# Kernel optimization log

Measured on AMD Instinct MI355X. Metric: run time of the kernel, lower is better.

The kernel has to match this reference:

```python
import math
import jax, jax.numpy as jnp
from jax import lax

D_MODEL = 1024
BATCH = 4
SEQ = 4096
DEPTH = 2

GRID_W = 64
CTX_LEN = 256
EPS = 1e-6
F32 = jnp.float32
HEAD_DIM = 64
ROPE_BASE = 10000.0

WA_HEADS = 4
WA_KV_HEADS = 2
WA_WINDOW = 128
WA_BLOCK = 128
NA_HEADS = 4
NA_MAX_KH = 8
NA_KW = 16
NA_QBW = 16
NA_KBW = NA_QBW + NA_KW
SSM_HEADS = 8
SSM_HEAD_DIM = 64
SSM_INNER = SSM_HEADS * SSM_HEAD_DIM
SSM_GROUPS = 2
SSM_STATE = 128
SSM_CONV = 7
SSM_CHUNK = 128
D_FF = ((8 * D_MODEL + 3 * 256 - 1) // (3 * 256)) * 256

QA_COLS = WA_HEADS * HEAD_DIM
QB_COLS = NA_HEADS * HEAD_DIM
Z_COLS = SSM_INNER
Q_SIDE = QA_COLS + QB_COLS + Z_COLS
KA_COLS = WA_KV_HEADS * HEAD_DIM
KB_COLS = NA_HEADS * HEAD_DIM
XBC_COLS = SSM_INNER + 2 * SSM_GROUPS * SSM_STATE
DT_COLS = 2 * SSM_HEADS
IN_COLS = Q_SIDE + 2 * KA_COLS + 2 * KB_COLS + XBC_COLS + DT_COLS
MIX_WIDTH = QA_COLS + QB_COLS + SSM_INNER


def rms_norm(x, g):
    xf = x.astype(F32)
    y = xf * lax.rsqrt(jnp.mean(xf * xf, axis=-1, keepdims=True) + EPS)
    return (y * g.astype(F32)).astype(x.dtype)


def modulate(h, shift, scale):
    return h * (1 + scale) + shift


def split_cols(p, sizes):
    out, off = [], 0
    for s in sizes:
        out.append(p[..., off:off + s])
        off += s
    return out


def rope_2d(x, rows, cols):
    d = x.shape[-1]
    half = d // 2
    quarter = half // 2
    inv_freq = ROPE_BASE ** (-jnp.arange(quarter, dtype=F32) / quarter)
    xf = x.astype(F32)

    def rot(xp, pos):
        ang = pos.astype(F32)[:, None] * inv_freq[None, :]
        cos = jnp.cos(ang)[None, :, None, :]
        sin = jnp.sin(ang)[None, :, None, :]
        x1, x2 = xp[..., :quarter], xp[..., quarter:]
        return jnp.concatenate([x1 * cos - x2 * sin, x2 * cos + x1 * sin], axis=-1)

    return jnp.concatenate([rot(xf[..., :half], rows), rot(xf[..., half:], cols)], axis=-1).astype(x.dtype)


def window_attention(q, k, v, k_ctx, v_ctx, sink):
    b, L, H, d = q.shape
    G = k.shape[2]
    rep = H // G
    blk = WA_BLOCK
    nb = L // blk
    Lc = k_ctx.shape[1]
    scale = d ** -0.5
    qb = q.reshape(b, nb, blk, G, rep, d)

    def band(t):
        tp = jnp.pad(t, ((0, 0), (blk, blk), (0, 0), (0, 0))).reshape(b, nb + 2, blk, G, d)
        return jnp.concatenate([tp[:, 0:nb], tp[:, 1:nb + 1], tp[:, 2:nb + 2]], axis=2)

    kb, vb = band(k), band(v)
    qpos = jnp.arange(nb)[:, None] * blk + jnp.arange(blk)[None, :]
    kpos = (jnp.arange(nb)[:, None] - 1) * blk + jnp.arange(3 * blk)[None, :]
    mask = ((jnp.abs(qpos[:, :, None] - kpos[:, None, :]) <= WA_WINDOW)
            & (kpos[:, None, :] >= 0) & (kpos[:, None, :] < L))
    s_loc = jnp.einsum('bnqgrd,bnkgd->bngrqk', qb, kb).astype(F32) * scale
    s_loc = jnp.where(mask[None, :, None, None], s_loc, -jnp.inf)
    s_ctx = jnp.einsum('bnqgrd,bcgd->bngrqc', qb, k_ctx).astype(F32) * scale
    s_sink = jnp.broadcast_to(sink.astype(F32).reshape(G, rep)[None, None, :, :, None, None],
                              s_loc.shape[:-1] + (1,))
    p = jax.nn.softmax(jnp.concatenate([s_loc, s_ctx, s_sink], axis=-1), axis=-1).astype(v.dtype)
    nk = 3 * blk
    o = (jnp.einsum('bngrqk,bnkgd->bnqgrd', p[..., :nk], vb)
         + jnp.einsum('bngrqc,bcgd->bnqgrd', p[..., nk:nk + Lc], v_ctx))
    return o.reshape(b, L, H * d)


def context_attention(q, k, v, sink):
    b, Lc, H, d = q.shape
    G = k.shape[2]
    rep = H // G
    qg = q.reshape(b, Lc, G, rep, d)
    s = jnp.einsum('bqgrd,bkgd->bgrqk', qg, k).astype(F32) * d ** -0.5
    if sink is not None:
        s_sink = jnp.broadcast_to(sink.astype(F32).reshape(G, rep)[None, :, :, None, None], s.shape[:-1] + (1,))
        s = jnp.concatenate([s, s_sink], axis=-1)
    p = jax.nn.softmax(s, axis=-1)[..., :Lc].astype(v.dtype)
    o = jnp.einsum('bgrqk,bkgd->bqgrd', p, v)
    return o.reshape(b, Lc, H * d)


def neighbourhood_attention(q, k, v, k_ctx, v_ctx, rpb, grid_rows):
    b, L, H, d = q.shape
    kh = min(NA_MAX_KH, grid_rows)
    ncb = GRID_W // NA_QBW
    scale = d ** -0.5
    r = jnp.arange(grid_rows)
    row_idx = jnp.clip(r - kh // 2, 0, grid_rows - kh)[:, None] + jnp.arange(kh)[None, :]
    cb = jnp.arange(ncb)
    col_idx = jnp.clip(cb * NA_QBW - NA_KW // 2, 0, GRID_W - NA_KBW)[:, None] + jnp.arange(NA_KBW)[None, :]
    qcol = cb[:, None] * NA_QBW + jnp.arange(NA_QBW)[None, :]
    cstart = jnp.clip(qcol - NA_KW // 2, 0, GRID_W - NA_KW)
    cmask = (col_idx[:, None, :] >= cstart[:, :, None]) & (col_idx[:, None, :] < cstart[:, :, None] + NA_KW)
    dy = row_idx - r[:, None] + (NA_MAX_KH - 1)
    dx = jnp.clip(col_idx[:, None, :] - qcol[:, :, None], -(NA_KW - 1), NA_KW - 1) + (NA_KW - 1)
    bias = rpb.astype(F32)[:, dy[:, None, None, :, None], dx[None, :, :, None, :]]
    bias = jnp.moveaxis(bias, 0, 2)
    qg = q.reshape(b, grid_rows, ncb, NA_QBW, H, d)
    kg = k.reshape(b, grid_rows, GRID_W, H, d)
    vg = v.reshape(b, grid_rows, GRID_W, H, d)
    ri = row_idx[:, None, :, None]
    ci = col_idx[None, :, None, :]
    kwin = kg[:, ri, ci]
    vwin = vg[:, ri, ci]
    s = jnp.einsum('brcqhd,brcyxhd->brchqyx', qg, kwin).astype(F32) * scale + bias[None]
    s = jnp.where(cmask[None, None, :, None, :, None, :], s, -jnp.inf)
    nloc = kh * NA_KBW
    s = s.reshape(b, grid_rows, ncb, H, NA_QBW, nloc)
    s_ctx = jnp.einsum('brcqhd,bkhd->brchqk', qg, k_ctx).astype(F32) * scale
    p = jax.nn.softmax(jnp.concatenate([s, s_ctx], axis=-1), axis=-1).astype(v.dtype)
    p_loc = p[..., :nloc].reshape(b, grid_rows, ncb, H, NA_QBW, kh, NA_KBW)
    o = (jnp.einsum('brchqyx,brcyxhd->brcqhd', p_loc, vwin)
         + jnp.einsum('brchqk,bkhd->brcqhd', p[..., nloc:], v_ctx))
    return o.reshape(b, L, H * d)


def depthwise_conv(x, w, bias):
    k = w.shape[0]
    y = lax.conv_general_dilated(x, w[:, None, :].astype(x.dtype), window_strides=(1,),
                                 padding=[(k // 2, k // 2)], dimension_numbers=('NWC', 'WIO', 'NWC'),
                                 feature_group_count=x.shape[-1])
    return y + bias


def ssm_prepare(xbc_raw, dt_raw, conv_w, conv_b, dt_bias):
    xbc = jax.nn.silu(depthwise_conv(xbc_raw, conv_w, conv_b))
    xs, bm, cm = split_cols(xbc, (SSM_INNER, SSM_GROUPS * SSM_STATE, SSM_GROUPS * SSM_STATE))
    b, L = xs.shape[:2]
    rep = SSM_HEADS // SSM_GROUPS
    xs = xs.reshape(b, L, SSM_HEADS, SSM_HEAD_DIM)
    bm = jnp.repeat(bm.reshape(b, L, SSM_GROUPS, SSM_STATE), rep, axis=2)
    cm = jnp.repeat(cm.reshape(b, L, SSM_GROUPS, SSM_STATE), rep, axis=2)
    dt = jax.nn.softplus(dt_raw.astype(F32) + dt_bias.astype(F32).reshape(2 * SSM_HEADS))
    return xs, bm, cm, dt.reshape(b, L, 2, SSM_HEADS)


def ssd_scan(x, dt, A, Bm, Cm, h0, with_output):
    b, L, H, P = x.shape
    N = Bm.shape[-1]
    Q = SSM_CHUNK
    nc = L // Q
    xc = x.astype(F32).reshape(b, nc, Q, H, P)
    dtc = dt.astype(F32).reshape(b, nc, Q, H)
    bc = Bm.astype(F32).reshape(b, nc, Q, H, N)
    cc = Cm.astype(F32).reshape(b, nc, Q, H, N)
    acum = jnp.cumsum(dtc * A, axis=2)
    decay_to_end = jnp.exp(acum[:, :, -1:, :] - acum)
    states = jnp.einsum('bcjhn,bcjh,bcjhp->bchpn', bc, decay_to_end * dtc, xc)
    chunk_decay = jnp.exp(acum[:, :, -1, :])

    def step(h, inp):
        st, dec = inp
        return h * dec[:, :, None, None] + st, h

    h_final, h_enter = lax.scan(step, h0, (jnp.moveaxis(states, 1, 0), jnp.moveaxis(chunk_decay, 1, 0)))
    if not with_output:
        return h_final
    h_enter = jnp.moveaxis(h_enter, 0, 1)
    seg = acum[:, :, :, None, :] - acum[:, :, None, :, :]
    lower = jnp.tril(jnp.ones((Q, Q), dtype=bool))
    decay_ij = jnp.exp(jnp.where(lower[None, None, :, :, None], seg, -jnp.inf))
    w = jnp.einsum('bcihn,bcjhn->bcijh', cc, bc) * decay_ij * dtc[:, :, None, :, :]
    y = (jnp.einsum('bcijh,bcjhp->bcihp', w, xc)
         + jnp.einsum('bcihn,bchpn->bcihp', cc, h_enter) * jnp.exp(acum)[..., None])
    return y.reshape(b, L, H, P), h_final


def ssd_bidir(xs, bm, cm, dt, A, h0_f, h0_b, with_output):
    rev = lambda t: jnp.flip(t, axis=1)
    fwd = ssd_scan(xs, dt[:, :, 0], A[0], bm, cm, h0_f, with_output)
    bwd = ssd_scan(rev(xs), rev(dt[:, :, 1]), A[1], rev(bm), rev(cm), h0_b, with_output)
    if not with_output:
        return fwd, bwd
    (y_f, h_f), (y_b, h_b) = fwd, bwd
    return y_f + rev(y_b), h_f, h_b


def ssm_output(y, xs, z, d_skip, g):
    b, L = y.shape[:2]
    y = y + d_skip.astype(F32)[:, None] * xs.astype(F32)
    y = y.reshape(b, L, SSM_INNER) * jax.nn.silu(z.astype(F32))
    return rms_norm(y, g).astype(z.dtype)


def swiglu(h, w_in, w_out):
    gate, up = jnp.split(h @ w_in, 2, axis=-1)
    return (jax.nn.silu(gate) * up) @ w_out


def hybrid_layer(xl, xc, sc, scc, rows, cols, grid_rows, w_mod, b_mod, g_mix, w_in, wa_sink, na_rpb,
                 conv_w, conv_b, dt_bias, a_log, d_skip, ssm_g, w_out, g_ffn, w_ffn_in, w_ffn_out, ctx_out):
    D = D_MODEL
    b, L, _ = xl.shape
    Lc = xc.shape[1]
    hd = HEAD_DIM
    mod_l = sc @ w_mod + b_mod
    sh1, sc1, gt1, sh2, sc2, gt2 = [m[:, None, :] for m in jnp.split(mod_l, 6, axis=-1)]
    n_ctx_mod = 6 if ctx_out else 2
    mods_c = jnp.split(scc @ w_mod[:, :n_ctx_mod * D] + b_mod[:n_ctx_mod * D], n_ctx_mod)

    hl = modulate(rms_norm(xl, g_mix), sh1, sc1)
    hc = modulate(rms_norm(xc, g_mix), mods_c[0], mods_c[1])
    kv_sizes = (KA_COLS, KA_COLS, KB_COLS, KB_COLS, XBC_COLS, DT_COLS)
# ... rest of the reference not shown
```

## Files before the change

### kernel.hip

```cpp
#include <hip/hip_runtime.h>
#include <hip/hip_cooperative_groups.h>
#include <cstdio>
#include <cstdint>
namespace cg = cooperative_groups;

#ifndef LAUNCH_PER_PHASE
#define LAUNCH_PER_PHASE 0
#endif

typedef unsigned short bf16_t;
typedef short bf16x8 __attribute__((ext_vector_type(8)));
typedef float f32x4 __attribute__((ext_vector_type(4)));
typedef unsigned u32x4 __attribute__((ext_vector_type(4)));
typedef unsigned u32x2 __attribute__((ext_vector_type(2)));
#define DEVI __device__ __forceinline__

constexpr int T = 16384, TC = 1024, TT = T + TC;
constexpr int PW = 2816;
constexpr int NPH = 20;
constexpr float EPSN = 1e-6f;

constexpr size_t SZ_WIN = (size_t)2944 * 1024 * 2, SZ_WOUT = (size_t)1024 * 1024 * 2, SZ_WFI = (size_t)5632 * 1024 * 2, SZ_WFO = (size_t)1024 * 2816 * 2;
constexpr size_t OFF_WIN = 0;
constexpr size_t OFF_WOUT = OFF_WIN + SZ_WIN;
// ... 279 lines not shown
            PG8_LDB(B0, 0, 0); PG8_SCHED; PG8_LDA(At, 0, 0); PG8_STAGE(PG8_SA(1, 1), a1 + hstep, voffA);
            PG8_WAIT_L(8); PG8_BAR; PG8_WAIT_L(0); PG8_MMA(0, 0, At, B0); PG8_BAR; PG8_SCHED;
            PG8_LDB(B1, 0, 1); PG8_STAGE(PG8_SB(0, 0), b2, voffB);
            PG8_BAR; PG8_WAIT_L(0); PG8_MMA(0, 1, At, B1); PG8_BAR;
            PG8_LDA(At, 0, 1); PG8_STAGE(PG8_SA(0, 0), a2, voffA);
            PG8_BAR; PG8_WAIT_L(0); PG8_MMA(1, 0, At, B0); PG8_BAR; PG8_SCHED;
            PG8_STAGE(PG8_SB(0, 1), b2 + hstep, voffB);
            PG8_WAIT_V(6); PG8_BAR; PG8_MMA(1, 1, At, B1); PG8_BAR;
            PG8_LDB(B0, 1, 0); PG8_SCHED; PG8_LDA(At, 1, 0); PG8_STAGE(PG8_SA(0, 1), a2 + hstep, voffA);
            PG8_WAIT_L(8); PG8_BAR; PG8_WAIT_L(0); PG8_MMA(0, 0, At, B0); PG8_BAR; PG8_SCHED;
            PG8_LDB(B1, 1, 1); PG8_STAGE(PG8_SB(1, 0), b3, voffB);
            PG8_BAR; PG8_WAIT_L(0); PG8_MMA(0, 1, At, B1); PG8_BAR;
            PG8_LDA(At, 1, 1); PG8_STAGE(PG8_SA(1, 0), a3, voffA);
            PG8_BAR; PG8_WAIT_L(0); PG8_MMA(1, 0, At, B0); PG8_BAR; PG8_SCHED;
            PG8_STAGE(PG8_SB(1, 1), b3 + hstep, voffB);
            PG8_WAIT_V(6); PG8_BAR; PG8_MMA(1, 1, At, B1); PG8_BAR;
            }
        }
        if constexpr (ALIGN_EPI) { if (wr == 0) PG8_BAR; }
        if constexpr (!Epi::AFTER_DRAIN) { E(acc, cur, wr, wc, fr, fq); S.done(cur); }
        if (!has_next) break;
#pragma unroll
        for (int a = 0; a < 2; ++a)
#pragma unroll
            for (int b = 0; b < 2; ++b)
#pragma unroll
                for (int m = 0; m < 4; ++m)
#pragma unroll
                    for (int n = 0; n < 2; ++n) acc[a][b][m][n] = (f32x4){0.f, 0.f, 0.f, 0.f};
        cur = nxt; cA = nA; cB = nB; ++ui;
        if constexpr (ALIGN_EPI) { if (wr == 1) PG8_BAR; }
    }
    PG8_WAIT_V(0);
    if constexpr (!ALIGN_EPI) { if (wr == 0) PG8_BAR; }
    PG8_BAR;
    if constexpr (Epi::AFTER_DRAIN) { E.fused(acc, cur, wr, wc, fr, fq, lds, wid, lane); S.done(cur); }
#undef PG8_SA
#undef PG8_SB
#undef PG8_STAGE
#undef PG8_LDA
#undef PG8_LDB
#undef PG8_MMA
#undef PG8_WAIT_V
#undef PG8_WAIT_L
#undef PG8_BAR
#undef PG8_SCHED
}
}

struct EpiInProj {
  static constexpr bool PERM = false, AFTER_DRAIN = false, MIDSCALE = false;
  unsigned char* ws;
  DEVI void operator()(const f32x4 (&acc)[2][2][4][2], const pg8::Unit& u, int wr, int wc, int fr, int fq) const {
    bf16_t* PROJ = (bf16_t*)(ws + OFF_PROJ); bf16_t* VT = (bf16_t*)(ws + OFF_VT); const float* rc = (const float*)(ws + OFF_ROPE);
    const int rowb = u.pm * 256 + wr * 64 + fr;
#pragma unroll
    for (int bj = 0; bj < 2; ++bj) {
      const int cb = u.pn * 256 + bj * 128;
      const bool isv = (cb == 1152) || (cb == 1536) || (cb == 1664);
      const bool do_rope = (cb < 256) || (cb == 1024);
      const float qs = cb < 512 ? 0.125f : 1.f;
      const int vchb = (cb == 1152 ? 0 : 128 + (cb - 1536)) + 32 * wc + 4 * fq;
#pragma unroll
      for (int ai = 0; ai < 2; ++ai)
#pragma unroll
        for (int m = 0; m < 4; ++m) {
          const int row = rowb + 128 * ai + 16 * m;
          f32x4 v0 = acc[ai][bj][m][0], v1 = acc[ai][bj][m][1];
          if (isv) {
#pragma unroll
            for (int e = 0; e < 4; ++e) { VT[(unsigned)((vchb + e) * TT + row)] = (bf16_t)(cvt_pk(v0[e], 0.f) & 0xffffu); VT[(unsigned)((vchb + 16 + e) * TT + row)] = (bf16_t)(cvt_pk(v1[e], 0.f) & 0xffffu); }
          } else {
            if (do_rope && row < T) {
              const int pos = row & 4095, pp = (wc & 1) ? (pos & 63) : (pos >> 6);
              const f32x4 cs = *(const f32x4*)(rc + pp * 16 + 4 * fq), sn = *(const f32x4*)(rc + 1024 + pp * 16 + 4 * fq);
#pragma unroll
              for (int e = 0; e < 4; ++e) { const float x1 = v0[e], x2 = v1[e]; v0[e] = x1 * cs[e] - x2 * sn[e]; v1[e] = x2 * cs[e] + x1 * sn[e]; }
            }
            u32x2 o0, o1; o0.x = cvt_pk(v0[0] * qs, v0[1] * qs); o0.y = cvt_pk(v0[2] * qs, v0[3] * qs); o1.x = cvt_pk(v1[0] * qs, v1[1] * qs); o1.y = cvt_pk(v1[2] * qs, v1[3] * qs);
            bf16_t* dst = PROJ + (unsigned)(row * PW + cb + 32 * wc + 4 * fq);
            *(u32x2*)dst = o0; *(u32x2*)(dst + 16) = o1;
          }
        }
    }
  }
};
struct EpiSwiglu {
  static constexpr bool PERM = false, AFTER_DRAIN = false, MIDSCALE = false;
  unsigned char* ws;
  DEVI void operator()(const f32x4 (&acc)[2][2][4][2], const pg8::Unit& u, int wr, int wc, int fr, int fq) const {
    bf16_t* G = (bf16_t*)(ws + OFF_PROJ);
    const int rowb = u.pm * 256 + wr * 64 + fr;
#pragma unroll
    for (int bj = 0; bj < 2; ++bj)
#pragma unroll
      for (int ai = 0; ai < 2; ++ai)
#pragma unroll
        for (int m = 0; m < 4; ++m) {
          const int row = rowb + 128 * ai + 16 * m;
          float o[4];
#pragma unroll
          for (int e = 0; e < 4; ++e) o[e] = silu_f(acc[ai][bj][m][0][e]) * acc[ai][bj][m][1][e];
          u32x2 ov; ov.x = cvt_pk(o[0], o[1]); ov.y = cvt_pk(o[2], o[3]);
          *(u32x2*)(G + (unsigned)(row * 2816 + u.pn * 128 + bj * 64 + wc * 16 + 4 * fq)) = ov;
        }
  }
};
template <bool MID>
struct EpiResid {
  static constexpr bool PERM = false, AFTER_DRAIN = false, MIDSCALE = MID;
  unsigned char* ws; const float* rin_lat; const float* rin_ctx; float* rout_lat; float* rout_ctx; int layer, gate_idx;
  DEVI void midscale(f32x4 (&acc)[2][2][4][2], const pg8::Unit& u, int wr, int fr) const {
    const float* ssq = (const float*)(ws + OFF_SSQ) + u.pm * 256 + wr * 64 + fr;
#pragma unroll
    for (int ai = 0; ai < 2; ++ai)
#pragma unroll
      for (int m = 0; m < 4; ++m) {
        const float rs = rsqrtf(ssq[128 * ai + 16 * m] * (1.f / 512.f) + EPSN);
#pragma unroll
        for (int bj = 0; bj < 2; ++bj) { acc[ai][bj][m][0] = acc[ai][bj][m][0] * rs; acc[ai][bj][m][1] = acc[ai][bj][m][1] * rs; }
      }
  }
  DEVI void operator()(const f32x4 (&acc)[2][2][4][2], const pg8::Unit& u, int wr, int wc, int fr, int fq) const {
    const bool lat = u.pm < T / 256;
    const int mr = lat ? (u.pm >> 4) : 4;
    const float* gpb = (const float*)(ws + OFF_MODS) + (size_t)(layer * 5 + mr) * 6144 + gate_idx * 1024;
    const float* rinb = lat ? rin_lat : rin_ctx; float* routb = lat ? rout_lat : rout_ctx;
    const int col0 = u.pn * 256 + wc * 32 + 4 * fq;
    const unsigned off0 = (unsigned)(((lat ? u.pm : u.pm - T / 256) * 256 + wr * 64 + fr) * 1024 + col0);
#pragma unroll
    for (int bj = 0; bj < 2; ++bj)
#pragma unroll
      for (int n = 0; n < 2; ++n) {
        const f32x4 gv = *(const f32x4*)(gpb + col0 + 128 * bj + 16 * n);
#pragma unroll
        for (int ai = 0; ai < 2; ++ai)
#pragma unroll
          for (int m = 0; m < 4; ++m) {
            const unsigned off = off0 + (unsigned)((128 * ai + 16 * m) * 1024 + 128 * bj + 16 * n);
            const f32x4 rv = *(const f32x4*)(rinb + off);
            f32x4 o;
#pragma unroll
            for (int e = 0; e < 4; ++e) o[e] = rv[e] + gv[e] * acc[ai][bj][m][n][e];
            *(f32x4*)(routb + off) = o;
          }
      }
  }
};
constexpr int MODE_INPROJ = 0, MODE_RESID = 1, MODE_SWIGLU = 2;
template <int MODE, bool ASCALE>
DEVI void gemm_phase(const Params& P, int layer) {
  constexpr int K = (MODE == MODE_RESID && !ASCALE) ? 2816 : 1024;
  constexpr int N = MODE == MODE_INPROJ ? 2816 : (MODE == MODE_SWIGLU ? 5632 : 1024);
  const int M = (MODE == MODE_INPROJ || layer == 0) ? TT : T;
  const bf16_t* A = (const bf16_t*)(P.ws + ((MODE == MODE_RESID && !ASCALE) ? OFF_PROJ : OFF_H));
  const bf16_t* Wt = (const bf16_t*)(P.ws + (MODE == MODE_INPROJ ? OFF_WIN : MODE == MODE_SWIGLU ? OFF_WFI : ASCALE ? OFF_WOUT : OFF_WFO));
  pg8::Gemm g{A, Wt, M, N, K}; pg8::StaticOrder S; S.init(M, N, (int)gridDim.x, (int)blockIdx.x);
  PG8_LAS unsigned char* lds = (PG8_LAS unsigned char*)smem;
  if constexpr (MODE == MODE_INPROJ) {
    EpiInProj E{P.ws};
    pg8::gemm_phase<EpiInProj, pg8::StaticOrder, true, true>(lds, g, S, E);
    const int lane = threadIdx.x & 63, r = lane & 15, q = lane >> 4;
    const bf16_t* Wd = Wt + (size_t)(2816 + r) * 1024 + 8 * q;
    float* DTb = (float*)(P.ws + OFF_DT);
    for (int tile = blockIdx.x * 8 + (threadIdx.x >> 6); tile < TT / 16; tile += gridDim.x * 8) {
      const bf16_t* Ar = A + (size_t)(16 * tile + r) * 1024 + 8 * q;
      f32x4 acc = (f32x4){0.f, 0.f, 0.f, 0.f};
#pragma unroll 8
      for (int s2 = 0; s2 < 32; ++s2) acc = mfma16(*(const bf16x8*)(Ar + 32 * s2), *(const bf16x8*)(Wd + 32 * s2), acc);
#pragma unroll
      for (int e = 0; e < 4; ++e) DTb[(size_t)(16 * tile + 4 * q + e) * 16 + r] = acc[e];
    }
  } else if constexpr (MODE == MODE_SWIGLU) {
    EpiSwiglu E{P.ws};
    pg8::gemm_phase<EpiSwiglu, pg8::StaticOrder, true, true>(lds, g, S, E);
  } else {
    float* XCp = (float*)(P.ws + OFF_XC);
    EpiResid<ASCALE> E{P.ws, (ASCALE && layer == 0) ? P.x : P.out, (ASCALE && layer == 0) ? P.ctx : XCp, P.out, XCp, layer, ASCALE ? 2 : 5};
    pg8::gemm_phase<EpiResid<ASCALE>, pg8::StaticOrder, true, true>(lds, g, S, E);
  }
}

template <int KIND>
NOINL void attn_item(const Params& P, int layer, int b, int i1, int i2, int isctx_) {
  unsigned char* const smh = smem + half_id() * HSTR;
  const bool isctx = isctx_ != 0;
  constexpr int NQT = (KIND == 1) ? 1 : 2;
  const int t = tid_opq(), lane = t & 63, w = t >> 6, r = lane & 15, q = lane >> 4, r7 = r & 7;
  const bf16_t* PROJ = (const bf16_t*)(P.ws + OFF_PROJ);
  const bf16_t* VT = (const bf16_t*)(P.ws + OFF_VT);
  bf16_t* MIX = (bf16_t*)(P.ws + OFF_H);
  constexpr bool DBL = (KIND == 1);
  constexpr int VSTR = DBL ? 272 : 136;
  constexpr int VOFF = DBL ? 16384 : 8192, BUFSZ = DBL ? 33792 : 16896;
  float* rpb = (float*)(smh + 2 * BUFSZ);
  const int col0 = w == 0 ? 0 : (w == 1 ? 8 : (w == 2 ? 24 : 32));
  int qrow[NQT]; int qcol, kcol, vch, ocol, ntile; bool has_sink = false; float sinkv = 0.f;
  int r0g = 0;
  if (KIND == 0 && !isctx) {
    const int n = i1, head = i2;
#pragma unroll
    for (int qt = 0; qt < NQT; ++qt) qrow[qt] = b * 4096 + 128 * n + 32 * w + 16 * qt + r;
    qcol = head * 64; kcol = 1024 + (head >> 1) * 64; vch = (head >> 1) * 64; ocol = 512 + head * 64; ntile = 10; has_sink = true; sinkv = P.wa_sink[layer * 4 + head];
  } else if (KIND == 1) {
    const int gr = i1, h = i2;
    qrow[0] = b * 4096 + gr * 64 + 16 * w + r;
    qcol = 256 + 64 * h; kcol = 1280 + 64 * h; vch = 128 + 64 * h; ocol = 768 + 64 * h; ntile = 8;
    r0g = gr - 4 < 0 ? 0 : (gr - 4 > 56 ? 56 : gr - 4);
    __syncthreads();
    for (int e = t; e < 465; e += 256) rpb[e] = P.na_rpb[(size_t)(layer * 4 + h) * 465 + e];
  } else {
    const int qb = i1, hh = i2;
#pragma unroll
    for (int qt = 0; qt < NQT; ++qt) qrow[qt] = T + b * 256 + 128 * qb + 32 * w + 16 * qt + r;
    ntile = 4;
    if (hh < 4) { qcol = hh * 64; kcol = 1024 + (hh >> 1) * 64; vch = (hh >> 1) * 64; ocol = 512 + hh * 64; has_sink = true; sinkv = P.wa_sink[layer * 4 + hh]; }
    else { const int h = hh - 4; qcol = 256 + 64 * h; kcol = 1280 + 64 * h; vch = 128 + 64 * h; ocol = 768 + 64 * h; }
  }
  bf16x8 qf[NQT][2];
#pragma unroll
  for (int qt = 0; qt < NQT; ++qt)
#pragma unroll
    for (int s = 0; s < 2; ++s) qf[qt][s] = *(const bf16x8*)(PROJ + (size_t)qrow[qt] * PW + qcol + 32 * s + 8 * q);
  f32x4 o[4][NQT]; float mrun[NQT], lrun[NQT];
#pragma unroll
  for (int qt = 0; qt < NQT; ++qt) { mrun[qt] = -1e30f; lrun[qt] = 0.f;
#pragma unroll
    for (int dt = 0; dt < 4; ++dt) o[dt][qt] = (f32x4){0.f, 0.f, 0.f, 0.f}; }

  const int skip = (KIND == 0 && !isctx && i1 == 0) ? 2 : 0;
  const int nvalid = ntile - skip - ((KIND == 0 && !isctx && i1 == 31) ? 2 : 0);
  const int skey = t >> 2, sc0 = (t & 3) * 2;
  u32x4 pk0, pk1, pv0, pv1, pk2, pk3, pv2, pv3;
#define KV_ROW0(IDX, TI, KROW0) const int TI = (IDX) < 4 ? (IDX) : (IDX) + skip; \
    const int KROW0 = TI < 4 ? T + b * 256 + 64 * TI : (KIND == 1 ? b * 4096 + (r0g + 2 * (TI - 4)) * 64 : b * 4096 + 128 * (i1 - 1) + 64 * (TI - 4));
#define KV_LOAD(IDX) { KV_ROW0(IDX, ti_, kr0_) \
    const bf16_t* kp = PROJ + (size_t)(kr0_ + skey) * PW + kcol + sc0 * 8; pk0 = *(const u32x4*)kp; pk1 = *(const u32x4*)(kp + 8); \
    const bf16_t* vp = VT + (size_t)(vch + skey) * TT + kr0_ + sc0 * 8; pv0 = *(const u32x4*)vp; pv1 = *(const u32x4*)(vp + 8); \
    if (DBL && ti_ >= 4) { pk2 = *(const u32x4*)(kp + 64 * PW); pk3 = *(const u32x4*)(kp + 64 * PW + 8); pv2 = *(const u32x4*)(vp + 64); pv3 = *(const u32x4*)(vp + 72); } }
#define KV_STORE(IDX) { KV_ROW0(IDX, tis_, krs_) (void)krs_; unsigned char* Kw = smh + ((IDX) & 1) * BUFSZ; unsigned char* Vw = Kw + VOFF; \
    *(u32x4*)(Kw + skey * 128 + ((sc0 ^ (skey & 7)) << 4)) = pk0; *(u32x4*)(Kw + skey * 128 + (((sc0 + 1) ^ (skey & 7)) << 4)) = pk1; \
    u32x2* dst = (u32x2*)(Vw + skey * VSTR + sc0 * 16); \
    dst[0] = (u32x2){pv0.x, pv0.y}; dst[1] = (u32x2){pv0.z, pv0.w}; dst[2] = (u32x2){pv1.x, pv1.y}; dst[3] = (u32x2){pv1.z, pv1.w}; \
    if (DBL && tis_ >= 4) { \
      *(u32x4*)(Kw + (skey + 64) * 128 + ((sc0 ^ (skey & 7)) << 4)) = pk2; *(u32x4*)(Kw + (skey + 64) * 128 + (((sc0 + 1) ^ (skey & 7)) << 4)) = pk3; \
      u32x2* dst2 = (u32x2*)(Vw + skey * VSTR + 128 + sc0 * 16); \
      dst2[0] = (u32x2){pv2.x, pv2.y}; dst2[1] = (u32x2){pv2.z, pv2.w}; dst2[2] = (u32x2){pv3.x, pv3.y}; dst2[3] = (u32x2){pv3.z, pv3.w}; } }
  __syncthreads();
  KV_LOAD(0);
  KV_STORE(0);
  if (nvalid > 1) KV_LOAD(1);
  __syncthreads();
#pragma unroll 1
  for (int idx = 0; idx < nvalid; ++idx) {
    KV_ROW0(idx, ti, krow0)
    (void)krow0;
    const int kbase = 128 * (i1 - 1) + 64 * (ti - 4); const int kr = r0g + 2 * (ti - 4);
    const bool local2 = DBL && ti >= 4;
    const unsigned char* Ks = smh + (idx & 1) * BUFSZ; const unsigned char* Vs = Ks + VOFF;
    f32x4 sc[4][NQT];
#pragma unroll
    for (int kt = 0; kt < 4; ++kt) {
      const int krow = (local2 ? (kt >> 1) * 64 + col0 + 16 * (kt & 1) : 16 * kt) + r;
      const bf16x8 kf0 = *(const bf16x8*)(Ks + krow * 128 + ((q ^ r7) << 4));
      const bf16x8 kf1 = *(const bf16x8*)(Ks + krow * 128 + (((4 + q) ^ r7) << 4));
#pragma unroll
      for (int qt = 0; qt < NQT; ++qt) { sc[kt][qt] = mfma16(kf0, qf[qt][0], (f32x4){0.f, 0.f, 0.f, 0.f}); sc[kt][qt] = mfma16(kf1, qf[qt][1], sc[kt][qt]); }
    }
    if (ti >= 4) {
      if (KIND == 0) {
#pragma unroll
        for (int qt = 0; qt < NQT; ++qt) { const int qpos = 128 * i1 + 32 * w + 16 * qt + r;
#pragma unroll
          for (int kt = 0; kt < 4; ++kt)
#pragma unroll
            for (int e = 0; e < 4; ++e) { const int d = qpos - (kbase + 16 * kt + 4 * q + e); if (d > 128 || d < -128) sc[kt][qt][e] = -1e30f; } }
      } else if (KIND == 1) {
        const int qc = 16 * w + r; const int cs = qc - 8 < 0 ? 0 : (qc - 8 > 48 ? 48 : qc - 8);
#pragma unroll
        for (int kt = 0; kt < 4; ++kt) {
          const int dy = kr + (kt >> 1) - i1 + 7;
#pragma unroll
          for (int e = 0; e < 4; ++e) { const int kc = col0 + 16 * (kt & 1) + 4 * q + e; const bool ok = (kc >= cs) && (kc < cs + 16);
            int dx = kc - qc + 15; dx = dx < 0 ? 0 : (dx > 30 ? 30 : dx);
            sc[kt][0][e] = ok ? sc[kt][0][e] + rpb[dy * 31 + dx] : -1e30f; }
        }
      }
    }
    bf16x8 pf[2][NQT];
#pragma unroll
    for (int qt = 0; qt < NQT; ++qt) {
      float mx = -1e30f;
#pragma unroll
      for (int kt = 0; kt < 4; ++kt)
#pragma unroll
        for (int e = 0; e < 4; ++e) mx = fmaxf(mx, sc[kt][qt][e]);
      mx = fmaxf(mx, __shfl_xor(mx, 16)); mx = fmaxf(mx, __shfl_xor(mx, 32));
      const float mn = fmaxf(mrun[qt], mx); const float alpha = __expf(mrun[qt] - mn); mrun[qt] = mn;
      float ls = 0.f;
#pragma unroll
      for (int kt = 0; kt < 4; ++kt)
#pragma unroll
        for (int e = 0; e < 4; ++e) { const float p = __expf(sc[kt][qt][e] - mn); sc[kt][qt][e] = p; ls += p; }
      lrun[qt] = lrun[qt] * alpha + ls;
#pragma unroll
      for (int dt = 0; dt < 4; ++dt) o[dt][qt] = o[dt][qt] * alpha;
#pragma unroll
      for (int s = 0; s < 2; ++s) {
        u32x4 pk; pk.x = cvt_pk(sc[2 * s][qt][0], sc[2 * s][qt][1]); pk.y = cvt_pk(sc[2 * s][qt][2], sc[2 * s][qt][3]);
        pk.z = cvt_pk(sc[2 * s + 1][qt][0], sc[2 * s + 1][qt][1]); pk.w = cvt_pk(sc[2 * s + 1][qt][2], sc[2 * s + 1][qt][3]);
        pf[s][qt] = as_bf16x8(pk);
      }
    }
#pragma unroll
    for (int s = 0; s < 2; ++s)
#pragma unroll
      for (int dt = 0; dt < 4; ++dt) {
        const int vkb = local2 ? 64 * s + col0 : 32 * s;
        const u32x2 lo = *(const u32x2*)(Vs + (16 * dt + r) * VSTR + (vkb + 4 * q) * 2);
        const u32x2 hi = *(const u32x2*)(Vs + (16 * dt + r) * VSTR + (vkb + 16 + 4 * q) * 2);
        const bf16x8 vf = as_bf16x8((u32x4){lo.x, lo.y, hi.x, hi.y});
#pragma unroll
        for (int qt = 0; qt < NQT; ++qt) o[dt][qt] = mfma16(vf, pf[s][qt], o[dt][qt]);
      }
    if (idx + 1 < nvalid) KV_STORE(idx + 1);
    __syncthreads();
    if (idx + 2 < nvalid) KV_LOAD(idx + 2);
  }
#pragma unroll
  for (int qt = 0; qt < NQT; ++qt) {
    float l = lrun[qt]; l += __shfl_xor(l, 16); l += __shfl_xor(l, 32);
    float mf = mrun[qt]; float scale;
    if (has_sink) { const float m2 = fmaxf(mf, sinkv); const float a = __expf(mf - m2); l = l * a + __expf(sinkv - m2); scale = a / l; }
    else scale = 1.f / l;
#pragma unroll
    for (int dt = 0; dt < 4; ++dt) {
      u32x2 ov; ov.x = cvt_pk(o[dt][qt][0] * scale, o[dt][qt][1] * scale); ov.y = cvt_pk(o[dt][qt][2] * scale, o[dt][qt][3] * scale);
      *(u32x2*)(MIX + (size_t)qrow[qt] * 1024 + ocol + 16 * dt + 4 * q) = ov;
    }
  }
}

DEVI void ssd_load_raw(unsigned char* raw, const bf16_t* PROJ, int rowbase, int lo, int hi, int col0) {
  for (int e = tid_opq(); e < 134 * 8; e += 256) {
    const int rr = e >> 3, ch = e & 7; const int row = rowbase - 3 + rr;
    u32x4 v = (u32x4){0u, 0u, 0u, 0u};
    if (row >= lo && row < hi) v = *(const u32x4*)(PROJ + (size_t)row * PW + col0 + ch * 8);
    *(u32x4*)(raw + rr * 128 + ch * 16) = v;
  }
}

template <bool TRANSP, bool WEIGHTED>
DEVI void ssd_conv(const unsigned char* raw, const float* cw  , const float* cb, unsigned char* out1, unsigned char* out2, const float* wt1, const float* wt2) {
  const int t_ = tid_opq(); const int c = t_ & 63, tq = t_ >> 6;
  float wj[7];
#pragma unroll
  for (int j = 0; j < 7; ++j) wj[j] = cw[j * 1024 + c];
  const float bias = cb[c];
  const bf16_t* rp = (const bf16_t*)raw + c;
  float w0 = bf2f(rp[(32 * tq + 0) * 64]), w1 = bf2f(rp[(32 * tq + 1) * 64]), w2 = bf2f(rp[(32 * tq + 2) * 64]), w3 = bf2f(rp[(32 * tq + 3) * 64]), w4 = bf2f(rp[(32 * tq + 4) * 64]), w5 = bf2f(rp[(32 * tq + 5) * 64]);
  float hold1[4], hold2[4];
#pragma unroll 1
  for (int tg = 0; tg < 8; ++tg) {
#pragma unroll
    for (int t4 = 0; t4 < 4; ++t4) {
      const int tok = 32 * tq + 4 * tg + t4;
      const float w6 = bf2f(rp[(tok + 6) * 64]);
      float v = bias + wj[0] * w0 + wj[1] * w1 + wj[2] * w2 + wj[3] * w3 + wj[4] * w4 + wj[5] * w5 + wj[6] * w6;
      v = silu_f(v);
      w0 = w1; w1 = w2; w2 = w3; w3 = w4; w4 = w5; w5 = w6;
      if (TRANSP) {
        hold1[t4] = WEIGHTED ? v * wt1[tok] : v;
        if (WEIGHTED) hold2[t4] = v * wt2[tok];
        if (t4 == 3) {
          u32x2 o; o.x = cvt_pk(hold1[0], hold1[1]); o.y = cvt_pk(hold1[2], hold1[3]);
          *(u32x2*)(out1 + c * 272 + (tok - 3) * 2) = o;
          if (WEIGHTED) { u32x2 o2; o2.x = cvt_pk(hold2[0], hold2[1]); o2.y = cvt_pk(hold2[2], hold2[3]); *(u32x2*)(out2 + c * 272 + (tok - 3) * 2) = o2; }
        }
      } else {
        *(bf16_t*)(out1 + tok * 128 + (((c >> 3) ^ (tok & 7)) << 4) + (c & 7) * 2) = (bf16_t)(cvt_pk(v, 0.f) & 0xffffu);
      }
    }
  }
}

constexpr int SM_RAW = 0, SM_X1 = 17152, SM_X2 = 34560, SM_BT = 51968, SM_SMALL = 69376;
constexpr int SM_XT = 17152, SM_BN = 34560, SM_CN = 50944;

NOINL void conv_item(const Params& P, int layer, int b, int cidx, int slab) {
  unsigned char* const smh = smem + half_id() * HSTR;
  const int t = tid_opq(), c = t & 63, tq = t >> 6;
  const bf16_t* PROJ = (const bf16_t*)(P.ws + OFF_PROJ);
  bf16_t* XN = (bf16_t*)(P.ws + OFF_XN);
  int rowbase, lo, hi;
  if (cidx < 2) { lo = T + b * 256; hi = lo + 256; rowbase = lo + cidx * 128; } else { lo = b * 4096; hi = lo + 4096; rowbase = lo + (cidx - 2) * 128; }
  __syncthreads();
  ssd_load_raw(smh + SM_RAW, PROJ, rowbase, lo, hi, 1792 + slab * 64);
  __syncthreads();
  const float* cw = P.conv_w + (size_t)layer * 7 * 1024 + slab * 64 + c;
  float wj[7];
#pragma unroll
  for (int j = 0; j < 7; ++j) wj[j] = cw[j * 1024];
  const float bias = P.conv_b[layer * 1024 + slab * 64 + c];
  const bf16_t* rp = (const bf16_t*)(smh + SM_RAW) + c;
  float w0 = bf2f(rp[(32 * tq + 0) * 64]), w1 = bf2f(rp[(32 * tq + 1) * 64]), w2 = bf2f(rp[(32 * tq + 2) * 64]), w3 = bf2f(rp[(32 * tq + 3) * 64]), w4 = bf2f(rp[(32 * tq + 4) * 64]), w5 = bf2f(rp[(32 * tq + 5) * 64]);
  const bool nat = slab >= 8, tr = slab < 12;
  bf16_t* trp = slab < 8 ? (bf16_t*)(P.ws + OFF_XTX) + (size_t)(slab * 64 + c) * TT : (bf16_t*)(P.ws + OFF_XTB) + (size_t)((slab - 8) * 64 + c) * TT;
#pragma unroll 1
  for (int tg = 0; tg < 4; ++tg) {
    float hold[8];
#pragma unroll
    for (int t8 = 0; t8 < 8; ++t8) {
      const int tok = 32 * tq + 8 * tg + t8;
      const float w6 = bf2f(rp[(tok + 6) * 64]);
      float v = bias + wj[0] * w0 + wj[1] * w1 + wj[2] * w2 + wj[3] * w3 + wj[4] * w4 + wj[5] * w5 + wj[6] * w6;
      v = silu_f(v);
      w0 = w1; w1 = w2; w2 = w3; w3 = w4; w4 = w5; w5 = w6;
      hold[t8] = v;
      if (nat) XN[(size_t)(rowbase + tok) * 512 + (slab - 8) * 64 + c] = (bf16_t)(cvt_pk(v, 0.f) & 0xffffu);
    }
    if (tr) {
      u32x4 o; o.x = cvt_pk(hold[0], hold[1]); o.y = cvt_pk(hold[2], hold[3]); o.z = cvt_pk(hold[4], hold[5]); o.w = cvt_pk(hold[6], hold[7]);
      *(u32x4*)(trp + rowbase + 32 * tq + 8 * tg) = o;
    }
  }
}

NOINL void ssd_state_item(const Params& P, int layer, int b, int cidx, int h) {
  unsigned char* const smh = smem + half_id() * HSTR;
  const int t = tid_opq(), lane = t & 63, w = t >> 6, r = lane & 15, q = lane >> 4;
  const bf16_t* PROJ = (const bf16_t*)(P.ws + OFF_PROJ);
  const float* DTb = (const float*)(P.ws + OFF_DT);
  bf16_t* ST = (bf16_t*)(P.ws + OFF_ST);
  float* CD = (float*)(P.ws + OFF_CD);
  float* sm = (float*)(smh + SM_SMALL);
  int rowbase, lo, hi;
  if (cidx < 2) { lo = T + b * 256; hi = lo + 256; rowbase = lo + cidx * 128; } else { lo = b * 4096; hi = lo + 4096; rowbase = lo + (cidx - 2) * 128; }
  const int g = h >> 2;
  const float Af = -__expf(P.a_log[layer * 16 + h]), Ab = -__expf(P.a_log[layer * 16 + 8 + h]);
  __syncthreads();
  float inf_ = 0.f, inb_ = 0.f, ab_ = 0.f;
  if (t < 128) {
    const float df = softplus_f(DTb[(size_t)(rowbase + t) * 16 + h] + P.dt_bias[layer * 16 + h]);
    const float db = softplus_f(DTb[(size_t)(rowbase + t) * 16 + 8 + h] + P.dt_bias[layer * 16 + 8 + h]);
    sm[256 + t] = df; sm[384 + t] = db;
    ab_ = db * Ab; inf_ = wave_incl_scan(df * Af, lane); inb_ = wave_incl_scan(ab_, lane);
    if (lane == 63) { sm[772 + w] = inf_; sm[774 + w] = inb_; }
  }
  __syncthreads();
  if (t < 128) {
    const float acf = inf_ + (w == 1 ? sm[772] : 0.f), totf = sm[772] + sm[773];
    const float preb = inb_ - ab_ + (w == 1 ? sm[774] : 0.f), totb = sm[774] + sm[775];
    sm[512 + t] = __expf(totf - acf) * sm[256 + t];
    sm[640 + t] = __expf(preb) * sm[384 + t];
    if (t == 0) { const int seq = (b * 8 + h) * 2; CD[seq * 34 + cidx] = __expf(totf); CD[(seq + 1) * 34 + cidx] = __expf(totb); }
  }
  __syncthreads();
  {
    const bf16_t* XTX = (const bf16_t*)(P.ws + OFF_XTX);
#pragma unroll
    for (int k = 0; k < 4; ++k) {
      const int e = t + 256 * k, p = e >> 4, c16 = e & 15;
      const u32x4 v = *(const u32x4*)(XTX + (size_t)(h * 64 + p) * TT + rowbase + c16 * 8);
      const float* wf = sm + 512 + c16 * 8; const float* wb = sm + 640 + c16 * 8;
      u32x4 of, ob;
      of.x = cvt_pk(bflo(v.x) * wf[0], bfhi(v.x) * wf[1]); of.y = cvt_pk(bflo(v.y) * wf[2], bfhi(v.y) * wf[3]); of.z = cvt_pk(bflo(v.z) * wf[4], bfhi(v.z) * wf[5]); of.w = cvt_pk(bflo(v.w) * wf[6], bfhi(v.w) * wf[7]);
      ob.x = cvt_pk(bflo(v.x) * wb[0], bfhi(v.x) * wb[1]); ob.y = cvt_pk(bflo(v.y) * wb[2], bfhi(v.y) * wb[3]); ob.z = cvt_pk(bflo(v.z) * wb[4], bfhi(v.z) * wb[5]); ob.w = cvt_pk(bflo(v.w) * wb[6], bfhi(v.w) * wb[7]);
      *(u32x4*)(smh + SM_X1 + p * 272 + c16 * 16) = of; *(u32x4*)(smh + SM_X2 + p * 272 + c16 * 16) = ob;
    }
  }
#pragma unroll 1
  for (int nh = 0; nh < 2; ++nh) {
    {
      const bf16_t* XTB = (const bf16_t*)(P.ws + OFF_XTB);
#pragma unroll
      for (int k = 0; k < 4; ++k) {
        const int e = t + 256 * k, n = e >> 4, c16 = e & 15;
        *(u32x4*)(smh + SM_BT + n * 272 + c16 * 16) = *(const u32x4*)(XTB + (size_t)(g * 128 + nh * 64 + n) * TT + rowbase + c16 * 8);
      }
    }
// ... 385 lines not shown
```

Before: 1.616 ms.

## Split layer-0 context residual GEMM into split-K tiles; single-buffer attention KV LDS

Residual GEMMs in layer 0 now run the main tiled GEMM only over the latent rows. The 1024 context rows are handled by a separate split-K loop in which 8 waves each take a slice of K, write partial sums to shared memory, then reduce them and apply the gated residual. This is meant to improve load balance for the small context tail. Separately, attention KV staging moves from a double-buffered LDS ring with two-ahead prefetch to a single buffer with one-ahead register prefetch and two barriers per tile. That halves LDS use, which may raise occupancy, but it adds a synchronisation point on each tile.

```diff
diff --git a/kernel.hip b/kernel.hip
--- a/kernel.hip
+++ b/kernel.hip
@@ -455,7 +455,7 @@
 DEVI void gemm_phase(const Params& P, int layer) {
   constexpr int K = (MODE == MODE_RESID && !ASCALE) ? 2816 : 1024;
   constexpr int N = MODE == MODE_INPROJ ? 2816 : (MODE == MODE_SWIGLU ? 5632 : 1024);
-  const int M = (MODE == MODE_INPROJ || layer == 0) ? TT : T;
+  const int M = (MODE == MODE_INPROJ || (layer == 0 && MODE != MODE_RESID)) ? TT : T;
   const bf16_t* A = (const bf16_t*)(P.ws + ((MODE == MODE_RESID && !ASCALE) ? OFF_PROJ : OFF_H));
   const bf16_t* Wt = (const bf16_t*)(P.ws + (MODE == MODE_INPROJ ? OFF_WIN : MODE == MODE_SWIGLU ? OFF_WFI : ASCALE ? OFF_WOUT : OFF_WFO));
   pg8::Gemm g{A, Wt, M, N, K}; pg8::StaticOrder S; S.init(M, N, (int)gridDim.x, (int)blockIdx.x);
@@ -481,6 +481,54 @@
     float* XCp = (float*)(P.ws + OFF_XC);
     EpiResid<ASCALE> E{P.ws, (ASCALE && layer == 0) ? P.x : P.out, (ASCALE && layer == 0) ? P.ctx : XCp, P.out, XCp, layer, ASCALE ? 2 : 5};
     pg8::gemm_phase<EpiResid<ASCALE>, pg8::StaticOrder, true, true>(lds, g, S, E);
+    if (layer == 0) {
+      const int lane = threadIdx.x & 63, r = lane & 15, q = lane >> 4, w8 = threadIdx.x >> 6;
+      const float* gpb = (const float*)(P.ws + OFF_MODS) + (size_t)(layer * 5 + 4) * 6144 + (ASCALE ? 2 : 5) * 1024;
+      const float* rinb = ASCALE ? P.ctx : XCp;
+      const float* ssq = (const float*)(P.ws + OFF_SSQ) + T;
+      constexpr int PER = K / 32 / 8;
+      float* part = (float*)smem;
+      for (int tl = blockIdx.x; tl < 256; tl += gridDim.x) {
+        const int r0 = (tl >> 4) * 64, n0 = (tl & 15) * 64;
+        const bf16_t* Ar = A + (size_t)(T + r0 + r) * K + w8 * PER * 32 + 8 * q;
+        const bf16_t* Br = Wt + (size_t)(n0 + r) * K + w8 * PER * 32 + 8 * q;
+        f32x4 acc[4][4];
+#pragma unroll
+        for (int i = 0; i < 4; ++i)
+#pragma unroll
+          for (int j = 0; j < 4; ++j) acc[i][j] = (f32x4){0.f, 0.f, 0.f, 0.f};
+#pragma unroll 2
+        for (int s2 = 0; s2 < PER; ++s2) {
+          bf16x8 af[4], bfr[4];
+#pragma unroll
+          for (int i = 0; i < 4; ++i) { af[i] = *(const bf16x8*)(Ar + (size_t)(16 * i) * K + 32 * s2); bfr[i] = *(const bf16x8*)(Br + (size_t)(16 * i) * K + 32 * s2); }
+#pragma unroll
+          for (int i = 0; i < 4; ++i)
+#pragma unroll
+            for (int j = 0; j < 4; ++j) acc[i][j] = mfma16(af[i], bfr[j], acc[i][j]);
+        }
+        const bool sc = ASCALE && w8 < 4;
+#pragma unroll
+        for (int i = 0; i < 4; ++i)
+#pragma unroll
+          for (int e = 0; e < 4; ++e) {
+            const float rs = sc ? rsqrtf(ssq[r0 + 16 * i + 4 * q + e] * (1.f / 512.f) + EPSN) : 1.f;
+#pragma unroll
+            for (int j = 0; j < 4; ++j) part[w8 * 4096 + (16 * i + 4 * q + e) * 64 + 16 * j + r] = acc[i][j][e] * rs;
+          }
+        __syncthreads();
+#pragma unroll
+        for (int k = 0; k < 8; ++k) {
+          const int o = (int)threadIdx.x + 512 * k, row = o >> 6, col = o & 63;
+          float sum = 0.f;
+#pragma unroll
+          for (int pw = 0; pw < 8; ++pw) sum += part[pw * 4096 + o];
+          const unsigned off = (unsigned)((r0 + row) * 1024 + n0 + col);
+          XCp[off] = rinb[off] + gpb[n0 + col] * sum;
+        }
+        __syncthreads();
+      }
+    }
   }
 }
 
@@ -495,8 +543,7 @@
   bf16_t* MIX = (bf16_t*)(P.ws + OFF_H);
   constexpr bool DBL = (KIND == 1);
   constexpr int VSTR = DBL ? 272 : 136;
-  constexpr int VOFF = DBL ? 16384 : 8192, BUFSZ = DBL ? 33792 : 16896;
-  float* rpb = (float*)(smh + 2 * BUFSZ);
+  unsigned char* Ks = smh; unsigned char* Vs = smh + (DBL ? 16384 : 8192); float* rpb = (float*)(smh + 33792);
   const int col0 = w == 0 ? 0 : (w == 1 ? 8 : (w == 2 ? 24 : 32));
   int qrow[NQT]; int qcol, kcol, vch, ocol, ntile; bool has_sink = false; float sinkv = 0.f;
   int r0g = 0;
@@ -541,26 +588,26 @@
     const bf16_t* kp = PROJ + (size_t)(kr0_ + skey) * PW + kcol + sc0 * 8; pk0 = *(const u32x4*)kp; pk1 = *(const u32x4*)(kp + 8); \
     const bf16_t* vp = VT + (size_t)(vch + skey) * TT + kr0_ + sc0 * 8; pv0 = *(const u32x4*)vp; pv1 = *(const u32x4*)(vp + 8); \
     if (DBL && ti_ >= 4) { pk2 = *(const u32x4*)(kp + 64 * PW); pk3 = *(const u32x4*)(kp + 64 * PW + 8); pv2 = *(const u32x4*)(vp + 64); pv3 = *(const u32x4*)(vp + 72); } }
-#define KV_STORE(IDX) { KV_ROW0(IDX, tis_, krs_) (void)krs_; unsigned char* Kw = smh + ((IDX) & 1) * BUFSZ; unsigned char* Vw = Kw + VOFF; \
-    *(u32x4*)(Kw + skey * 128 + ((sc0 ^ (skey & 7)) << 4)) = pk0; *(u32x4*)(Kw + skey * 128 + (((sc0 + 1) ^ (skey & 7)) << 4)) = pk1; \
-    u32x2* dst = (u32x2*)(Vw + skey * VSTR + sc0 * 16); \
-    dst[0] = (u32x2){pv0.x, pv0.y}; dst[1] = (u32x2){pv0.z, pv0.w}; dst[2] = (u32x2){pv1.x, pv1.y}; dst[3] = (u32x2){pv1.z, pv1.w}; \
-    if (DBL && tis_ >= 4) { \
-      *(u32x4*)(Kw + (skey + 64) * 128 + ((sc0 ^ (skey & 7)) << 4)) = pk2; *(u32x4*)(Kw + (skey + 64) * 128 + (((sc0 + 1) ^ (skey & 7)) << 4)) = pk3; \
-      u32x2* dst2 = (u32x2*)(Vw + skey * VSTR + 128 + sc0 * 16); \
-      dst2[0] = (u32x2){pv2.x, pv2.y}; dst2[1] = (u32x2){pv2.z, pv2.w}; dst2[2] = (u32x2){pv3.x, pv3.y}; dst2[3] = (u32x2){pv3.z, pv3.w}; } }
-  __syncthreads();
   KV_LOAD(0);
-  KV_STORE(0);
-  if (nvalid > 1) KV_LOAD(1);
-  __syncthreads();
 #pragma unroll 1
   for (int idx = 0; idx < nvalid; ++idx) {
     KV_ROW0(idx, ti, krow0)
     (void)krow0;
     const int kbase = 128 * (i1 - 1) + 64 * (ti - 4); const int kr = r0g + 2 * (ti - 4);
     const bool local2 = DBL && ti >= 4;
-    const unsigned char* Ks = smh + (idx & 1) * BUFSZ; const unsigned char* Vs = Ks + VOFF;
+    __syncthreads();
+    {
+      *(u32x4*)(Ks + skey * 128 + ((sc0 ^ (skey & 7)) << 4)) = pk0; *(u32x4*)(Ks + skey * 128 + (((sc0 + 1) ^ (skey & 7)) << 4)) = pk1;
+      u32x2* dst = (u32x2*)(Vs + skey * VSTR + sc0 * 16);
+      dst[0] = (u32x2){pv0.x, pv0.y}; dst[1] = (u32x2){pv0.z, pv0.w}; dst[2] = (u32x2){pv1.x, pv1.y}; dst[3] = (u32x2){pv1.z, pv1.w};
+      if (local2) {
+        *(u32x4*)(Ks + (skey + 64) * 128 + ((sc0 ^ (skey & 7)) << 4)) = pk2; *(u32x4*)(Ks + (skey + 64) * 128 + (((sc0 + 1) ^ (skey & 7)) << 4)) = pk3;
+        u32x2* dst2 = (u32x2*)(Vs + skey * VSTR + 128 + sc0 * 16);
+        dst2[0] = (u32x2){pv2.x, pv2.y}; dst2[1] = (u32x2){pv2.z, pv2.w}; dst2[2] = (u32x2){pv3.x, pv3.y}; dst2[3] = (u32x2){pv3.z, pv3.w};
+      }
+    }
+    __syncthreads();
+    if (idx + 1 < nvalid) KV_LOAD(idx + 1);
     f32x4 sc[4][NQT];
 #pragma unroll
     for (int kt = 0; kt < 4; ++kt) {
@@ -626,9 +673,6 @@
 #pragma unroll
         for (int qt = 0; qt < NQT; ++qt) o[dt][qt] = mfma16(vf, pf[s][qt], o[dt][qt]);
       }
-    if (idx + 1 < nvalid) KV_STORE(idx + 1);
-    __syncthreads();
-    if (idx + 2 < nvalid) KV_LOAD(idx + 2);
   }
 #pragma unroll
   for (int qt = 0; qt < NQT; ++qt) {
```

Result: faster. 1.552 ms (-4.0%).
